# Performance work log

Measured on AMD Instinct MI355X. Metric: run time of the kernel, lower is better.

## Reference

```python
import math
import jax
import jax.numpy as jnp
from jax import lax

D_MODEL = 1024
BATCH = 4
SEQ = 8192
DEPTH = 4
DEC_BATCH = 16
DEC_SEQ = 32
PAST_LEN = 2048

CHUNK = 64
Q_BLOCK = 128
EPS = 1e-6
A_HEADS = 4
A_HEAD_DIM = 64
A_VDIM = 2 * A_HEAD_DIM
A_WIDTH = A_HEADS * A_VDIM
ROPE_DIM = A_HEAD_DIM // 4
ROPE_THETA = 500000.0
G_HEADS = 4
G_DK = 64
G_DV = 128
G_WIDTH = G_HEADS * G_DV
G_GATE_RANK = 16
G_GATE_TAU = 16.0
LRU_WIDTH = 512
LRU_BLOCKS = 8
LRU_BLOCK = LRU_WIDTH // LRU_BLOCKS
LRU_CONV = 4
LRU_C = 8.0
D_FF = 2816
FFN_CONV = 3
N_BRANCH = 3
PROJ_SPLITS = (2 * A_HEADS * A_HEAD_DIM, 2 * A_HEADS * A_HEAD_DIM, A_WIDTH, G_HEADS * G_DK, G_HEADS * G_DK, G_WIDTH, G_WIDTH, G_GATE_RANK, LRU_WIDTH, LRU_WIDTH)
PROJ_WIDTH = sum(PROJ_SPLITS)


def rmsnorm(x, g):
    xf = x.astype(jnp.float32)
    y = xf * lax.rsqrt(jnp.mean(xf * xf, axis=-1, keepdims=True) + EPS) * g.astype(jnp.float32)
    return y.astype(x.dtype)


def head_rmsnorm(o, g):
    return o * lax.rsqrt(jnp.mean(o * o, axis=-1, keepdims=True) + EPS) * g.astype(jnp.float32)


def split_cols(z, widths):
    outs = []
    start = 0
    for w in widths:
        outs.append(z[..., start:start + w])
        start += w
    return outs


def causal_dwconv(x, buf, w, b):
    width = w.shape[0]
    t = x.shape[1]
    xp = jnp.concatenate([buf.astype(x.dtype), x], axis=1)
    y = b
    for j in range(width):
        y = y + xp[:, j:j + t] * w[j]
    return y, xp[:, t:]


def rope(x, pos):
    half = ROPE_DIM // 2
    inv = ROPE_THETA ** (-jnp.arange(half, dtype=jnp.float32) / half)
    ang = pos[:, None] * inv[None, :]
    cos = jnp.cos(ang)[:, None, None, :]
    sin = jnp.sin(ang)[:, None, None, :]
    x1 = x[..., :half]
    x2 = x[..., half:ROPE_DIM]
    return jnp.concatenate([x1 * cos - x2 * sin, x2 * cos + x1 * sin, x[..., ROPE_DIM:]], axis=-1)


def diff_scores(q, k, v, mask, lam):
    s = jnp.einsum('bqhcd,bkhcd->bhcqk', q, k) * (A_HEAD_DIM ** -0.5)
    s = jnp.where(mask, s, -jnp.inf)
    p = jax.nn.softmax(s, axis=-1)
    p = p[:, :, 0] - lam * p[:, :, 1]
    return jnp.einsum('bhqk,bkhe->bqhe', p, v)


def diff_attention(q, k, v, q_pos, k_pos, lam):
    b, t, h, _, d = q.shape
    qc = q_pos // CHUNK
    kc = k_pos // CHUNK
    if t > Q_BLOCK and t % Q_BLOCK == 0:
        nb = t // Q_BLOCK
        qb = q.reshape(b, nb, Q_BLOCK, h, 2, d).swapaxes(0, 1)
        qcb = qc.reshape(nb, Q_BLOCK)

        def block(args):
            qi, qci = args
            return diff_scores(qi, k, v, kc[None, :] <= qci[:, None], lam)

        o = lax.map(block, (qb, qcb))
        return o.swapaxes(0, 1).reshape(b, t, h, v.shape[-1])
    return diff_scores(q, k, v, kc[None, :] <= qc[:, None], lam)


def gla_chunk(s0, q, k, v, la):
    L = q.shape[1]
    b_cum = jnp.cumsum(la, axis=1)
    inter = jnp.einsum('bthk,bhkv->bthv', q * jnp.exp(b_cum), s0)
    tri = jnp.tril(jnp.ones((L, L), dtype=bool))
    dif = b_cum[:, :, None] - b_cum[:, None, :]
    decay = jnp.exp(jnp.where(tri[None, :, :, None, None], dif, -jnp.inf))
    att = jnp.einsum('bthk,btshk,bshk->bhts', q, decay, k)
    intra = jnp.einsum('bhts,bshv->bthv', att, v)
    b_last = b_cum[:, -1]
    s_new = jnp.exp(b_last)[..., None] * s0 + jnp.einsum('bshk,bshv->bhkv', k * jnp.exp(b_last[:, None] - b_cum), v)
    return s_new, inter + intra


def gla(q, k, v, la, s0):
    b, t, h, _ = q.shape
    L = min(CHUNK, t)
    nc = t // L

    def to_blocks(a):
        return a.reshape(b, nc, L, h, a.shape[-1]).swapaxes(0, 1)

    def step(s, inp):
        qc, kc, vc, lc = inp
        return gla_chunk(s, qc, kc, vc, lc)

    s_fin, o = lax.scan(step, s0, (to_blocks(q), to_blocks(k), to_blocks(v), to_blocks(la)))
    return s_fin, o.swapaxes(0, 1).reshape(b, t, h, v.shape[-1])


def _lin_combine(e1, e2):
    a1, b1 = e1
    a2, b2 = e2
    return a1 * a2, a2 * b1 + b2


def rg_lru(xc, h0, wa, ba, wx, bx, lam):
    b, t, w = xc.shape
    xf = xc.astype(jnp.float32)
    xb = xf.reshape(b, t, LRU_BLOCKS, LRU_BLOCK)
    r = jax.nn.sigmoid(jnp.einsum('btni,nij->btnj', xb, wa.astype(jnp.float32)).reshape(b, t, w) + ba.astype(jnp.float32))
    i = jax.nn.sigmoid(jnp.einsum('btni,nij->btnj', xb, wx.astype(jnp.float32)).reshape(b, t, w) + bx.astype(jnp.float32))
    log_a = -LRU_C * r * jax.nn.softplus(-lam.astype(jnp.float32))
    a = jnp.exp(log_a)
    u = jnp.sqrt(-jnp.expm1(2.0 * log_a)) * (i * xf)
    a_cum, h_zero = lax.associative_scan(_lin_combine, (a, u), axis=1)
    h = a_cum * h0[:, None, :] + h_zero
    return h, h[:, -1]


def layer(x, l, k_past, v_past, s_gla, lru_buf, h_lru, ffn_buf, params):
    (norm_mix, w_in, lambda_qk, attn_subln, w_gla_gate2, b_gla_gate, gla_norm, lru_conv_w, lru_conv_b,
     lru_wa, lru_ba, lru_wx, lru_bx, lru_lambda, w_branch_attn, w_branch_gla, w_branch_lru, w_merge, b_merge,
     w_out, norm_ffn, w_ffn_gate, ffn_conv_w, ffn_conv_b, w_ffn_up, w_ffn_down) = params
    f32 = jnp.float32
    dt = x.dtype
    b, t, _ = x.shape
    p_len = k_past.shape[1]
    xn = rmsnorm(x, norm_mix)
    z = xn @ w_in
    aq, ak, av, gq, gk, gv, gr, ga, lx, lg = split_cols(z, PROJ_SPLITS)

    q_pos = p_len + jnp.arange(t, dtype=jnp.int32)
    k_pos = jnp.arange(p_len + t, dtype=jnp.int32)
    rp = q_pos.astype(f32)
    q = rope(aq.astype(f32).reshape(b, t, A_HEADS, 2, A_HEAD_DIM), rp)
    k = rope(ak.astype(f32).reshape(b, t, A_HEADS, 2, A_HEAD_DIM), rp)
    v = av.astype(f32).reshape(b, t, A_HEADS, A_VDIM)
    k_all = jnp.concatenate([k_past.astype(f32), k], axis=1)
    v_all = jnp.concatenate([v_past.astype(f32), v], axis=1)
    lam_init = 0.8 - 0.6 * math.exp(-0.3 * l)
    lq = lambda_qk.astype(f32)
    lam = jnp.exp(jnp.sum(lq[0] * lq[1])) - jnp.exp(jnp.sum(lq[2] * lq[3])) + lam_init
    o = diff_attention(q, k_all, v_all, q_pos, k_pos, lam)
    o = head_rmsnorm(o, attn_subln) * (1.0 - lam_init)
    y_attn = o.reshape(b, t, A_WIDTH).astype(dt) @ w_branch_attn

    gq_ = gq.astype(f32).reshape(b, t, G_HEADS, G_DK) * (G_DK ** -0.5)
    gk_ = gk.astype(f32).reshape(b, t, G_HEADS, G_DK)
    gv_ = gv.astype(f32).reshape(b, t, G_HEADS, G_DV)
    la = jax.nn.log_sigmoid((ga @ w_gla_gate2 + b_gla_gate).astype(f32)).reshape(b, t, G_HEADS, G_DK) / G_GATE_TAU
    s_new, go = gla(gq_, gk_, gv_, la, s_gla.astype(f32))
    go = head_rmsnorm(go, gla_norm) * jax.nn.silu(gr.astype(f32).reshape(b, t, G_HEADS, G_DV))
    y_gla = go.reshape(b, t, G_WIDTH).astype(dt) @ w_branch_gla

    xc, lru_buf_new = causal_dwconv(lx, lru_buf, lru_conv_w, lru_conv_b)
    h, h_last = rg_lru(xc, h_lru.astype(f32), lru_wa, lru_ba, lru_wx, lru_bx, lru_lambda)
    y_lru = (h * jax.nn.gelu(lg.astype(f32))).astype(dt) @ w_branch_lru

    g = jax.nn.sigmoid((xn @ w_merge + b_merge).astype(f32)).reshape(b, t, N_BRANCH, D_MODEL)
    merged = g[:, :, 0] * y_attn.astype(f32) + g[:, :, 1] * y_gla.astype(f32) + g[:, :, 2] * y_lru.astype(f32)
    x = x + merged.astype(dt) @ w_out

    hn = rmsnorm(x, norm_ffn)
    gu = hn @ w_ffn_gate
    gc, ffn_buf_new = causal_dwconv(gu, ffn_buf, ffn_conv_w, ffn_conv_b)
    f = jax.nn.gelu(gc.astype(f32)) * (hn @ w_ffn_up).astype(f32)
    x = x + f.astype(dt) @ w_ffn_down
    return x, (k.astype(dt), v.astype(dt), s_new.astype(dt), lru_buf_new, h_last.astype(dt), ffn_buf_new)


def trunk(x, cache_k, cache_v, st_gla, st_lru_conv, st_lru_h, st_ffn_conv, layer_params, norm_final):
    outs = [[], [], [], [], [], []]
    for l in range(DEPTH):
        p = tuple(w[l] for w in layer_params)
        x, new = layer(x, l, cache_k[l], cache_v[l], st_gla[l], st_lru_conv[l], st_lru_h[l], st_ffn_conv[l], p)
        for lst, a in zip(outs, new):
            lst.append(a)
    y = rmsnorm(x, norm_final)
    return y, [jnp.stack(lst) for lst in outs]


def setup_inputs(seed: int = 0) -> dict:
    key = jax.random.key(seed)
    ks = iter(list(jax.random.split(key, 64)))
    f32 = jnp.float32

    def nrm(shape, scale):
        return jax.random.normal(next(ks), shape, f32) * scale

    def gain(shape):
        return 1.0 + nrm(shape, 0.02)

    u = jax.random.uniform(next(ks), (DEPTH, LRU_WIDTH), f32, 0.9, 0.999)
    base = u ** (1.0 / LRU_C)
    lru_lambda = jnp.log(base) - jnp.log1p(-base)
    return {
        'x_prompt': nrm((BATCH, SEQ, D_MODEL), 1.0),
        'x_sample': nrm((DEC_BATCH, DEC_SEQ, D_MODEL), 1.0),
        'cache_attn_k': nrm((DEPTH, DEC_BATCH, PAST_LEN, A_HEADS, 2, A_HEAD_DIM), 1.0),
        'cache_attn_v': nrm((DEPTH, DEC_BATCH, PAST_LEN, A_HEADS, A_VDIM), 1.0),
        'state_gla': nrm((DEPTH, DEC_BATCH, G_HEADS, G_DK, G_DV), 1.0),
        'state_lru_conv': nrm((DEPTH, DEC_BATCH, LRU_CONV - 1, LRU_WIDTH), 1.0),
        'state_lru_h': nrm((DEPTH, DEC_BATCH, LRU_WIDTH), 0.5),
        'state_ffn_conv': nrm((DEPTH, DEC_BATCH, FFN_CONV - 1, D_FF), 1.0),
        'norm_mix': gain((DEPTH, D_MODEL)),
        'w_in': nrm((DEPTH, D_MODEL, PROJ_WIDTH), D_MODEL ** -0.5),
        'lambda_qk': nrm((DEPTH, 4, A_HEAD_DIM), 0.1),
        'attn_subln': gain((DEPTH, A_VDIM)),
        'w_gla_gate2': nrm((DEPTH, G_GATE_RANK, G_HEADS * G_DK), G_GATE_RANK ** -0.5),
        'b_gla_gate': nrm((DEPTH, G_HEADS * G_DK), 0.01),
        'gla_norm': gain((DEPTH, G_DV)),
        'lru_conv_w': nrm((DEPTH, LRU_CONV, LRU_WIDTH), 0.5),
# ... rest of the reference not shown
```

## Files before the change

### kernel.hip

```cpp
#include <hip/hip_runtime.h>
#include <hip/hip_cooperative_groups.h>
#include <cstdio>
namespace cg = cooperative_groups;

#define DI __device__ __forceinline__
typedef unsigned short u16;
using bf16x8 = __attribute__((ext_vector_type(8))) short;
using f32x4 = __attribute__((ext_vector_type(4))) float;
using u32x4 = __attribute__((ext_vector_type(4))) unsigned;
#define MFMA16(a, b, c) __builtin_amdgcn_mfma_f32_16x16x32_bf16((a), (b), (c), 0, 0, 0)

constexpr int DM = 1024, PB = 4, PT = 8192, SBT = 16, STT = 32, PAST = 2048, NL = 4;
constexpr int MP = PB * PT, MS = SBT * STT, MT = MP + MS;
constexpr int SKP = 2112;
constexpr int SKV = PAST + STT;
constexpr int DFF = 2816, PW = 4112, PWP = 4224;
constexpr int NGI = PB * 4 * 128 + SBT * 4;
constexpr int NLC = MP / 64 + SBT;
constexpr float EPS = 1e-6f;
constexpr float QSCALE = 0.125f * 1.4426950408889634f;
constexpr int LDK = 1088;

constexpr size_t W_IN = 0, W_MG = W_IN + (size_t)4096 * LDK, W_BR = W_MG + (size_t)3072 * LDK, W_OUT = W_BR + (size_t)3 * 1024 * 512,
                 W_FG = W_OUT + (size_t)1024 * 3072, W_FU = W_FG + (size_t)DFF * LDK, W_FD = W_FU + (size_t)DFF * LDK,
                 W_WA = W_FD + (size_t)1024 * DFF, W_WX = W_WA + 32768, W_LAYER = W_WX + 32768;

struct Params {
  const float* in[35];
  float* out;
  char* ws;
};

constexpr size_t al(size_t x) { return (x + 255) & ~(size_t)255; }
constexpr size_t O_WT = 0;
constexpr size_t O_ROPE = al(O_WT + W_LAYER * NL * 2);
constexpr size_t O_LAM = al(O_ROPE + 2 * 8192 * 8 * 4);
constexpr size_t O_BAR = al(O_LAM + 256);
constexpr size_t O_XN = al(O_BAR + 4096 * 4);
constexpr size_t O_REG = al(O_XN + (size_t)MT * LDK * 2);
constexpr size_t O_QB = O_REG;
constexpr size_t O_KB = al(O_QB + (size_t)MT * 512 * 2);
constexpr size_t O_KS = al(O_KB + (size_t)MP * 512 * 2);
constexpr size_t O_VT = al(O_KS + (size_t)SBT * SKP * 512 * 2);
constexpr size_t O_VTS = al(O_VT + (size_t)MP * 512 * 2);
constexpr size_t O_GQ = al(O_VTS + (size_t)SBT * SKP * 512 * 2);
constexpr size_t O_GK = al(O_GQ + (size_t)MT * 256 * 2);
constexpr size_t O_GV = al(O_GK + (size_t)MT * 256 * 2);
constexpr size_t O_GR = al(O_GV + (size_t)MT * 512 * 2);
constexpr size_t O_GA = al(O_GR + (size_t)MT * 512 * 2);
constexpr size_t O_LX = al(O_GA + (size_t)MT * 16 * 4);
constexpr size_t O_LG = al(O_LX + (size_t)MT * 512 * 4);
constexpr size_t O_KVT = al(O_LG + (size_t)MT * 512 * 2);
constexpr size_t O_DEC = al(O_KVT + (size_t)NGI * 8192 * 2);
constexpr size_t O_HL = al(O_DEC + (size_t)NGI * 64 * 4);
constexpr size_t O_PP = al(O_HL + (size_t)MT * 512 * 2);
constexpr size_t O_CA = al(O_PP + (size_t)MT * 512 * 2);
constexpr size_t O_CH = al(O_CA + (size_t)NLC * 512 * 4);
constexpr size_t O_HS = al(O_CH + (size_t)NLC * 512 * 4);
constexpr size_t O_OA = al(O_HS + (size_t)NLC * 512 * 4);
constexpr size_t O_OG = al(O_OA + (size_t)MT * 512 * 2);
constexpr size_t O_OL = al(O_OG + (size_t)MT * 512 * 2);
constexpr size_t O_END1 = al(O_OL + (size_t)MT * 512 * 2);
constexpr size_t O_YP = O_QB;
static_assert(O_YP + (size_t)MT * 3072 * 2 <= O_OA, "Y buffer overlaps live mixer outputs");
constexpr size_t O_GU = O_REG;
constexpr size_t O_FF = al(O_GU + (size_t)MT * DFF * 2);
constexpr size_t O_END2 = al(O_FF + (size_t)MT * DFF * 2);
constexpr size_t WS_NEED = O_END1 > O_END2 ? O_END1 : O_END2;

constexpr size_t Y_P = 0, Y_S = Y_P + (size_t)MP * 1024, K_P = Y_S + (size_t)MS * 1024, V_P = K_P + (size_t)NL * MP * 512,
                 GLA_P = V_P + (size_t)NL * MP * 512, LC_P = GLA_P + (size_t)NL * PB * 32768, LH_P = LC_P + (size_t)NL * PB * 3 * 512,
                 FC_P = LH_P + (size_t)NL * PB * 512, K_S = FC_P + (size_t)NL * PB * 2 * DFF, V_S = K_S + (size_t)NL * MS * 512,
                 GLA_S = V_S + (size_t)NL * MS * 512, LC_S = GLA_S + (size_t)NL * SBT * 32768, LH_S = LC_S + (size_t)NL * SBT * 3 * 512,
                 FC_S = LH_S + (size_t)NL * SBT * 512, OUT_TOTAL = FC_S + (size_t)NL * SBT * 2 * DFF;

DI int TID() { int t = threadIdx.x & 255; asm volatile("" : "+v"(t)); return t; }
DI int TID512() { int t = threadIdx.x; asm volatile("" : "+v"(t)); return t; }
DI u16 f2bf(float x) { __bf16 h = (__bf16)x; return __builtin_bit_cast(u16, h); }
DI float bf2f(u16 h) { return __uint_as_float(((unsigned)h) << 16); }
typedef __bf16 bf16v2_t __attribute__((ext_vector_type(2)));
typedef float f32v2_t __attribute__((ext_vector_type(2)));
DI unsigned pack2(float a, float b) { f32v2_t v = {a, b}; bf16v2_t r = __builtin_convertvector(v, bf16v2_t); return __builtin_bit_cast(unsigned, r); }
DI float sigmoidf_(float x) { return __builtin_amdgcn_rcpf(1.f + __expf(-x)); }
DI float gelu_tanh(float x) { float u = 0.7978845608028654f * (x + 0.044715f * x * x * x); return x * sigmoidf_(2.f * u); }
DI float softplusf_(float x) { return fmaxf(x, 0.f) + __logf(1.f + __expf(-fabsf(x))); }
DI float quad_max(float v) {
  auto a = __builtin_amdgcn_permlane16_swap(__float_as_uint(v), __float_as_uint(v), false, false);
  v = fmaxf(__uint_as_float(a[0]), __uint_as_float(a[1]));
  auto b = __builtin_amdgcn_permlane32_swap(__float_as_uint(v), __float_as_uint(v), false, false);
  return fmaxf(__uint_as_float(b[0]), __uint_as_float(b[1]));
}
DI float wave_sum(float v) {
  for (int o = 32; o > 0; o >>= 1) v += __shfl_xor(v, o);
  return v;
}

DI void gemm512(const u16* __restrict__ A, int lda, const u16* __restrict__ B, int ldb, int K, f32x4 (&acc)[8][4], char* smem) {
  const int tid = TID512(), lane = tid & 63, wid = tid >> 6, wr = wid >> 2, wc = wid & 3, fr = lane & 15, fq = lane >> 4;
  const int lrow = tid >> 3;
  const int gch = (tid & 7) ^ ((lrow >> 1) & 7);
  const unsigned aov = (unsigned)(lrow * lda + gch * 8);
  const unsigned bov = (unsigned)(lrow * ldb + gch * 8);
  const int soff = tid * 16;
  const int sw = (fr >> 1) & 7;
  const int aoff = (wr * 128 + fr) * 128, boff = 32768 + (wc * 64 + fr) * 128;
  const int nk = K >> 6;
  asm volatile("s_waitcnt vmcnt(0) lgkmcnt(0)" ::: "memory");
  __builtin_amdgcn_s_barrier();
#pragma unroll
  for (int i = 0; i < 4; ++i) {
    __builtin_amdgcn_global_load_lds((const unsigned*)((A + (size_t)i * 64 * lda) + aov), (unsigned*)(smem + soff + i * 8192), 16, 0, 0);
    __builtin_amdgcn_global_load_lds((const unsigned*)((B + (size_t)i * 64 * ldb) + bov), (unsigned*)(smem + 32768 + soff + i * 8192), 16, 0, 0);
  }
  asm volatile("s_waitcnt vmcnt(0)" ::: "memory");
  __builtin_amdgcn_s_barrier();
  for (int kt = 0; kt < nk; ++kt) {
    const int buf = kt & 1;
    if (kt + 1 < nk) {
      char* st = smem + (buf ^ 1) * 65536 + soff;
      const u16* An = A + (kt + 1) * 64;
      const u16* Bn = B + (kt + 1) * 64;
#pragma unroll
      for (int i = 0; i < 4; ++i) {
        __builtin_amdgcn_global_load_lds((const unsigned*)((An + (size_t)i * 64 * lda) + aov), (unsigned*)(st + i * 8192), 16, 0, 0);
        __builtin_amdgcn_global_load_lds((const unsigned*)((Bn + (size_t)i * 64 * ldb) + bov), (unsigned*)(st + 32768 + i * 8192), 16, 0, 0);
      }
    }
    const char* Sb = smem + buf * 65536;
#pragma unroll
    for (int ks = 0; ks < 2; ++ks) {
      const int co = ((ks * 4 + fq) ^ sw) << 4;
      bf16x8 bfr[4], af[8];
#pragma unroll
      for (int n = 0; n < 4; ++n) bfr[n] = *(const bf16x8*)(Sb + boff + n * 2048 + co);
#pragma unroll
      for (int m = 0; m < 8; ++m) af[m] = *(const bf16x8*)(Sb + aoff + m * 2048 + co);
      __builtin_amdgcn_sched_barrier(0);
#pragma unroll
      for (int m = 0; m < 8; ++m)
#pragma unroll
        for (int n = 0; n < 4; ++n) acc[m][n] = MFMA16(af[m], bfr[n], acc[m][n]);
      __builtin_amdgcn_sched_barrier(0);
    }
    asm volatile("s_waitcnt vmcnt(0) lgkmcnt(0)" ::: "memory");
    __builtin_amdgcn_s_barrier();
  }
}
DI void zero_acc8(f32x4 (&acc)[8][4]) {
#pragma unroll
  for (int m = 0; m < 8; ++m)
#pragma unroll
    for (int n = 0; n < 4; ++n) acc[m][n] = f32x4{0.f, 0.f, 0.f, 0.f};
}
#define EPI_IDS const int tid = TID512(), lane = tid & 63, wid = tid >> 6, wr = wid >> 2, wc = wid & 3, fr = lane & 15, fq = lane >> 4


constexpr int IMG_LD = 264;
constexpr int IMGF_LD = 260;
DI void img_barrier() { asm volatile("s_waitcnt vmcnt(0) lgkmcnt(0)" ::: "memory"); __builtin_amdgcn_s_barrier(); }
template <bool ROPE>
DI float epi_val(const f32x4 (&acc)[8][4], int m, int n, int j, const float* cs4, const float* sn4, int fr) {
  float v = acc[m][n][j];
  if (ROPE && n == 0) {
    const float pr = __shfl_xor(v, 8);
    v = (fr < 8) ? v * cs4[j] - pr * sn4[j] : v * cs4[j] + pr * sn4[j];
  }
  return v;
}
template <bool ROPE>
DI void img_put_bf16(const f32x4 (&acc)[8][4], char* smem, int rowoff, float scale, int prow0, const float* cosT) {
  EPI_IDS;
  u16* img = (u16*)smem + (wr * 128 + fq * 4 + rowoff) * IMG_LD + wc * 64 + fr;
#pragma unroll
  for (int m = 0; m < 8; ++m) {
    float cs4[4] = {0.f, 0.f, 0.f, 0.f}, sn4[4] = {0.f, 0.f, 0.f, 0.f};
    if (ROPE) {
#pragma unroll
      for (int j = 0; j < 4; ++j) { const int pos = prow0 + wr * 128 + m * 16 + fq * 4 + j; cs4[j] = cosT[pos * 8 + (fr & 7)]; sn4[j] = cosT[8192 * 8 + pos * 8 + (fr & 7)]; }
    }
#pragma unroll
    for (int n = 0; n < 4; ++n)
#pragma unroll
      for (int j = 0; j < 4; ++j) img[(m * 16 + j) * IMG_LD + n * 16] = f2bf(epi_val<ROPE>(acc, m, n, j, cs4, sn4, fr) * scale);
  }
}
DI void img_store_bf16(u16* dst, int ld, const char* smem, int rowoff) {
  const int tid = TID512();
#pragma unroll
  for (int q = 0; q < 16; ++q) {
    const int slot = tid + q * 512, row = slot >> 5, c16 = slot & 31;
    *(u32x4*)(dst + (size_t)row * ld + c16 * 8) = *(const u32x4*)(smem + (row + rowoff) * (IMG_LD * 2) + c16 * 16);
  }
}
DI void img_load_bf16(const u16* src, int ld, char* smem, int nrows, int rowoff) {
  for (int slot = TID512(); slot < nrows * 32; slot += 512) {
    const int row = slot >> 5, c16 = slot & 31;
    *(u32x4*)(smem + (row + rowoff) * (IMG_LD * 2) + c16 * 16) = *(const u32x4*)(src + (size_t)row * ld + c16 * 8);
  }
}
template <bool ROPE>
DI void imgf_put(const f32x4 (&acc)[8][4], int h, char* smem, int prow0, const float* cosT) {
  EPI_IDS;
  if (wr == h) {
    float* f = (float*)smem + (fq * 4) * IMGF_LD + wc * 64 + fr;
#pragma unroll
    for (int m = 0; m < 8; ++m) {
      float cs4[4] = {0.f, 0.f, 0.f, 0.f}, sn4[4] = {0.f, 0.f, 0.f, 0.f};
      if (ROPE) {
#pragma unroll
        for (int j = 0; j < 4; ++j) { const int pos = prow0 + wr * 128 + m * 16 + fq * 4 + j; cs4[j] = cosT[pos * 8 + (fr & 7)]; sn4[j] = cosT[8192 * 8 + pos * 8 + (fr & 7)]; }
      }
#pragma unroll
      for (int n = 0; n < 4; ++n)
#pragma unroll
        for (int j = 0; j < 4; ++j) f[(m * 16 + j) * IMGF_LD + n * 16] = epi_val<ROPE>(acc, m, n, j, cs4, sn4, fr);
    }
  }
}
template <bool ADD>
DI void imgf_store(float* dst, int ld, const char* smem) {
  const int tid = TID512();
  const unsigned o0 = (unsigned)((tid >> 6) * ld + (tid & 63) * 4);
  const char* src = smem + (tid >> 6) * (IMGF_LD * 4) + (tid & 63) * 16;
#pragma unroll
  for (int q = 0; q < 16; ++q) {
    if ((q & 3) == 0) asm volatile("" ::: "memory");
    float4 v = *(const float4*)(src + q * 8 * (IMGF_LD * 4));
    float4* d = (float4*)(dst + (o0 + (unsigned)(q * 8 * ld)));
    if (ADD) { const float4 x = *d; v.x += x.x; v.y += x.y; v.z += x.z; v.w += x.w; }
    *d = v;
  }
}
template <bool ADD, bool ROPE>
DI void tile_out_f32(const f32x4 (&acc)[8][4], float* dst, int ld, char* smem, int prow0, const float* cosT) {
#pragma unroll 1
  for (int h = 0; h < 2; ++h) {
    img_barrier();
    imgf_put<ROPE>(acc, h, smem, prow0, cosT);
    img_barrier();
    imgf_store<ADD>(dst + (size_t)h * 128 * ld, ld, smem);
  }
}
// ... 203 lines not shown
          } else {
            const int ck = col - 512;
            if (isS) {
              p.out[K_S + ((size_t)l * MS + (row - MP)) * 512 + ck] = v;
              KS[((size_t)b * SKP + PAST + t) * 512 + ck] = f2bf(v);
            } else {
              p.out[K_P + ((size_t)l * MP + row) * 512 + ck] = v;
              KB[(size_t)row * 512 + ck] = f2bf(v);
            }
          }
        }
    }
  } else if (nt < 6) {
    u16* VT = (u16*)(p.ws + O_VT);
    u16* VTS = (u16*)(p.ws + O_VTS);
#pragma unroll
    for (int m = 0; m < 8; ++m) {
      asm volatile("" ::: "memory");
#pragma unroll
      for (int n = 0; n < 4; ++n) {
        const int rowb = row0 + wr * 128 + m * 16 + fq * 4;
        const int cv = col0 - 1024 + wc * 64 + n * 16 + fr;
        const int h = cv >> 7, vd = cv & 127;
        int b, t;
        if (isS) { int rs = rowb - MP; b = rs >> 5; t = rs & 31; } else { b = rowb >> 13; t = rowb & 8191; }
#pragma unroll
        for (int j = 0; j < 4; ++j) {
          if (isS) p.out[V_S + ((size_t)l * MS + (rowb + j - MP)) * 512 + cv] = acc[m][n][j];
          else p.out[V_P + ((size_t)l * MP + rowb + j) * 512 + cv] = acc[m][n][j];
        }
        uint2 pk = {pack2(acc[m][n][0], acc[m][n][1]), pack2(acc[m][n][2], acc[m][n][3])};
        if (isS) *(uint2*)(VTS + ((size_t)(b * 4 + h) * 128 + vd) * SKP + PAST + t) = pk;
        else *(uint2*)(VT + ((size_t)(b * 4 + h) * 128 + vd) * PT + t) = pk;
      }
    }
  } else {
    u16* dst16 = nullptr; float* dst32 = nullptr; int ld = 512, cbase = 0; float scale = 1.f;
    if (nt == 6) { dst16 = (u16*)(p.ws + O_GQ); ld = 256; cbase = 1536; scale = 0.125f; }
    else if (nt == 7) { dst16 = (u16*)(p.ws + O_GK); ld = 256; cbase = 1792; }
    else if (nt < 10) { dst16 = (u16*)(p.ws + O_GV); cbase = 2048; }
    else if (nt < 12) { dst16 = (u16*)(p.ws + O_GR); cbase = 2560; }
    else if (nt < 14) { dst32 = (float*)(p.ws + O_LX); cbase = 3072; }
    else { dst16 = (u16*)(p.ws + O_LG); cbase = 3584; }
#pragma unroll
    for (int m = 0; m < 8; ++m) {
      asm volatile("" ::: "memory");
#pragma unroll
      for (int n = 0; n < 4; ++n)
#pragma unroll
        for (int j = 0; j < 4; ++j) {
          const int row = row0 + wr * 128 + m * 16 + fq * 4 + j;
          const int c = col0 + wc * 64 + n * 16 + fr - cbase;
          const float v = acc[m][n][j] * scale;
          if (dst16) dst16[(size_t)row * ld + c] = f2bf(v);
          else dst32[(size_t)row * ld + c] = v;
        }
    }
  }
}

DI void cache_conv_item(const Params& p, int l, int it, char* smem) {
  const int tid = TID();
  if (it < PB_KC) {
    const float* src = p.in[2] + (size_t)l * SBT * PAST * 512;
    u16* KS = (u16*)(p.ws + O_KS);
#pragma unroll
    for (int i = 0; i < 4; ++i) {
      size_t e = (size_t)it * 4096 + (size_t)(tid + i * 256) * 4;
      float4 v = *(const float4*)(src + e);
      size_t b = e / ((size_t)PAST * 512), r = e % ((size_t)PAST * 512);
      *(uint2*)(KS + b * SKP * 512 + r) = uint2{pack2(v.x, v.y), pack2(v.z, v.w)};
    }
    return;
  }
  it -= PB_KC;
  const int b = it / 256, r = it % 256, ptile = r / 8, ctile = r % 8;
  const float* src = p.in[3] + ((size_t)l * SBT + b) * PAST * 512;
  u16* VTS = (u16*)(p.ws + O_VTS);
  transpose_tile(src, 512, ptile * 64, ctile * 64, 64, VTS + (size_t)b * 512 * SKP, SKP, ctile * 64, (float*)smem);
}

DI int kswz(int key) { return (((key >> 3) & 3) << 2) | (key & 3); }

DI void attn_item(const Params& p, int l, int idx, char* smem) {
  const int tid = TID512(), lane = tid & 63, wid = tid >> 6, fr = lane & 15, fq = lane >> 4;
  bool isS; int b, h, cp;
  if (idx < 1024) {
    isS = false;
    const int r = idx >> 8, pos = idx & 255, q = pos >> 4, base = 63 - 16 * r;
    cp = (r & 1) ? base - 15 + q : base - q;
    b = (pos & 15) >> 2; h = pos & 3;
  } else { isS = true; const int s = idx - 1024; b = s >> 2; h = s & 3; cp = 0; }
  const int nkt = isS ? 33 : 2 * cp + 2;
  const int klen = isS ? SKV : nkt * 64;
  const int mykt = isS ? 33 : (wid < 4 ? 2 * cp + 1 : 2 * cp + 2);
  const u16* QB = (const u16*)(p.ws + O_QB);
  const u16* Kg = isS ? (const u16*)(p.ws + O_KS) + (size_t)b * SKP * 512 + h * 128 : (const u16*)(p.ws + O_KB) + (size_t)b * PT * 512 + h * 128;
  const int vstride = isS ? SKP : PT;
  const u16* Vg = (isS ? (const u16*)(p.ws + O_VTS) : (const u16*)(p.ws + O_VT)) + (size_t)(b * 4 + h) * 128 * vstride;
  const int qrow0 = isS ? MP + b * 32 : b * PT + cp * 128;
  const bool wactive = isS ? (wid < 2) : true;
  const int qrow = qrow0 + wid * 16 + fr;
  bf16x8 qf[2][2];
#pragma unroll
  for (int mp = 0; mp < 2; ++mp)
#pragma unroll
    for (int ks = 0; ks < 2; ++ks)
      qf[mp][ks] = wactive ? *(const bf16x8*)(QB + (size_t)qrow * 512 + h * 128 + mp * 64 + ks * 32 + fq * 8) : bf16x8{0, 0, 0, 0, 0, 0, 0, 0};
  f32x4 ot[2][8];
#pragma unroll
  for (int mp = 0; mp < 2; ++mp)
#pragma unroll
    for (int n = 0; n < 8; ++n) ot[mp][n] = f32x4{0.f, 0.f, 0.f, 0.f};
  float mrun[2] = {-INFINITY, -INFINITY}, lrun[2] = {0.f, 0.f};
  char* Ks = smem;
  char* Vs = smem + 32768;
  const int kkey = tid >> 4, vvd = tid >> 3;
  const int kgch = (tid & 15) ^ kswz(kkey);
  const int vgch = (tid & 7) ^ ((vvd >> 1) & 7);
  const int soff = tid * 16;
  asm volatile("s_waitcnt vmcnt(0) lgkmcnt(0)" ::: "memory");
  __builtin_amdgcn_s_barrier();
#pragma unroll
  for (int i = 0; i < 2; ++i) {
    __builtin_amdgcn_global_load_lds((const unsigned*)(Kg + (size_t)(kkey + i * 32) * 512 + kgch * 8), (unsigned*)(Ks + soff + i * 8192), 16, 0, 0);
    __builtin_amdgcn_global_load_lds((const unsigned*)(Vg + (size_t)(vvd + i * 64) * vstride + vgch * 8), (unsigned*)(Vs + soff + i * 8192), 16, 0, 0);
  }
  asm volatile("s_waitcnt vmcnt(0)" ::: "memory");
  asm volatile("" ::"v"(qf[0][0]), "v"(qf[0][1]), "v"(qf[1][0]), "v"(qf[1][1]));
  __builtin_amdgcn_s_barrier();
  for (int kt = 0; kt < nkt; ++kt) {
    const int buf = kt & 1;
    const bool more = kt + 1 < nkt;
    if (more) {
      const int nb = buf ^ 1;
#pragma unroll
      for (int i = 0; i < 2; ++i) {
        __builtin_amdgcn_global_load_lds((const unsigned*)(Kg + (size_t)((kt + 1) * 64 + kkey + i * 32) * 512 + kgch * 8), (unsigned*)(Ks + nb * 16384 + soff + i * 8192), 16, 0, 0);
        __builtin_amdgcn_global_load_lds((const unsigned*)(Vg + (size_t)(vvd + i * 64) * vstride + (kt + 1) * 64 + vgch * 8), (unsigned*)(Vs + nb * 16384 + soff + i * 8192), 16, 0, 0);
      }
    }
    const bool active = wactive && kt < mykt;
    if (active) {
      const char* Kb = Ks + buf * 16384;
      const char* Vb = Vs + buf * 16384;
      f32x4 st[2][4];
      {
        bf16x8 kf[2][4][2];
#pragma unroll
        for (int mp = 0; mp < 2; ++mp)
#pragma unroll
          for (int mt = 0; mt < 4; ++mt) {
            const int key = 32 * (mt >> 1) + 8 * (fr >> 2) + 4 * (mt & 1) + (fr & 3);
#pragma unroll
            for (int ks = 0; ks < 2; ++ks) kf[mp][mt][ks] = *(const bf16x8*)(Kb + key * 256 + (((mp * 8 + ks * 4 + fq) ^ kswz(key)) << 4));
          }
#pragma unroll
        for (int mp = 0; mp < 2; ++mp)
#pragma unroll
          for (int mt = 0; mt < 4; ++mt) {
            f32x4 a = MFMA16(kf[mp][mt][0], qf[mp][0], (f32x4{0.f, 0.f, 0.f, 0.f}));
            st[mp][mt] = MFMA16(kf[mp][mt][1], qf[mp][1], a);
          }
      }
      const bool needmask = (kt + 1) * 64 > klen;
#pragma unroll
      for (int mp = 0; mp < 2; ++mp) {
        if (needmask) {
#pragma unroll
          for (int mt = 0; mt < 4; ++mt)
#pragma unroll
            for (int j = 0; j < 4; ++j) {
              const int key = kt * 64 + 32 * (mt >> 1) + 8 * fq + 4 * (mt & 1) + j;
              if (key >= klen) st[mp][mt][j] = -INFINITY;
            }
        }
        float mx = -INFINITY;
#pragma unroll
        for (int mt = 0; mt < 4; ++mt)
#pragma unroll
          for (int j = 0; j < 4; ++j) mx = fmaxf(mx, st[mp][mt][j]);
        mx = quad_max(mx);
        const float mold = mrun[mp];
        const float mnew = fmaxf(mold, mx);
        mrun[mp] = mnew;
        float ps = 0.f;
#pragma unroll
        for (int mt = 0; mt < 4; ++mt)
#pragma unroll
          for (int j = 0; j < 4; ++j) { float e = __builtin_amdgcn_exp2f(st[mp][mt][j] - mnew); st[mp][mt][j] = e; ps += e; }
        if (__any(mnew > mold)) {
          const float alpha = __builtin_amdgcn_exp2f(mold - mnew);
          lrun[mp] *= alpha;
#pragma unroll
          for (int n = 0; n < 8; ++n) { ot[mp][n][0] *= alpha; ot[mp][n][1] *= alpha; ot[mp][n][2] *= alpha; ot[mp][n][3] *= alpha; }
        }
        lrun[mp] += ps;
      }
      bf16x8 pf[2][2];
#pragma unroll
      for (int mp = 0; mp < 2; ++mp)
#pragma unroll
        for (int s = 0; s < 2; ++s) {
          uint4 u = {pack2(st[mp][2 * s][0], st[mp][2 * s][1]), pack2(st[mp][2 * s][2], st[mp][2 * s][3]),
                     pack2(st[mp][2 * s + 1][0], st[mp][2 * s + 1][1]), pack2(st[mp][2 * s + 1][2], st[mp][2 * s + 1][3])};
          pf[mp][s] = __builtin_bit_cast(bf16x8, u);
        }
#pragma unroll
      for (int nh = 0; nh < 2; ++nh) {
        bf16x8 vf[4][2];
#pragma unroll
        for (int n = 0; n < 4; ++n) {
          const int vd = (nh * 4 + n) * 16 + fr;
#pragma unroll
          for (int s = 0; s < 2; ++s) vf[n][s] = *(const bf16x8*)(Vb + vd * 128 + (((s * 4 + fq) ^ ((vd >> 1) & 7)) << 4));
        }
#pragma unroll
        for (int n = 0; n < 4; ++n)
#pragma unroll
          for (int s = 0; s < 2; ++s) {
            ot[0][nh * 4 + n] = MFMA16(vf[n][s], pf[0][s], ot[0][nh * 4 + n]);
            ot[1][nh * 4 + n] = MFMA16(vf[n][s], pf[1][s], ot[1][nh * 4 + n]);
          }
      }
    }
    asm volatile("s_waitcnt vmcnt(0) lgkmcnt(0)" ::: "memory");
    __builtin_amdgcn_s_barrier();
  }
  if (wactive) {
    float l0 = lrun[0], l1 = lrun[1];
    l0 += __shfl_xor(l0, 16); l0 += __shfl_xor(l0, 32);
    l1 += __shfl_xor(l1, 16); l1 += __shfl_xor(l1, 32);
    const float lam = ((const float*)(p.ws + O_LAM))[l];
    const float lam_init = 0.8f - 0.6f * __expf(-0.3f * (float)l);
    const float i0 = 1.f / l0, i1 = lam / l1;
    float ss = 0.f;
#pragma unroll
    for (int n = 0; n < 8; ++n)
#pragma unroll
      for (int j = 0; j < 4; ++j) { float o = ot[0][n][j] * i0 - ot[1][n][j] * i1; ot[0][n][j] = o; ss += o * o; }
    ss += __shfl_xor(ss, 16); ss += __shfl_xor(ss, 32);
    const float rs = rsqrtf(ss * (1.f / 128.f) + EPS) * (1.f - lam_init);
    const float* g = p.in[11] + (size_t)l * 128;
    u16* OA = (u16*)(p.ws + O_OA) + (size_t)qrow * 512 + h * 128;
#pragma unroll
    for (int n = 0; n < 8; ++n) {
      const int vd = n * 16 + fq * 4;
      float4 gg = *(const float4*)(g + vd);
      *(uint2*)(OA + vd) = uint2{pack2(ot[0][n][0] * rs * gg.x, ot[0][n][1] * rs * gg.y), pack2(ot[0][n][2] * rs * gg.z, ot[0][n][3] * rs * gg.w)};
    }
  }
}

constexpr int LP = 72;
constexpr int BCS = 68;
DI void gla_decode(int gi, bool& isS, int& b, int& h, int& c, int& row0, int& Lc) {
  if (gi < PB * 4 * 128) { isS = false; c = gi & 127; h = (gi >> 7) & 3; b = gi >> 9; row0 = b * PT + c * 64; Lc = 64; }
  else { isS = true; int s = gi - PB * 4 * 128; b = s >> 2; h = s & 3; c = 0; row0 = MP + b * 32; Lc = 32; }
}
DI void gla_bcum(const Params& p, int l, int row0, int Lc, int h, float* bc, float* tot, float* gas) {
  const int tid = TID(), kd = tid & 63, tq = tid >> 6;
  const float* W2 = p.in[12] + (size_t)l * 16 * 256 + h * 64 + kd;
  const float b2 = p.in[13][(size_t)l * 256 + h * 64 + kd];
  const float* GA = (const float*)(p.ws + O_GA);
  {
    const int r = tid >> 2, part = tid & 3;
    float4 v = {0.f, 0.f, 0.f, 0.f};
    if (r < Lc) v = *(const float4*)(GA + (size_t)(row0 + r) * 16 + part * 4);
    *(float4*)(gas + r * 16 + part * 4) = v;
  }
  float w[16];
#pragma unroll
  for (int r = 0; r < 16; ++r) w[r] = W2[r * 256];
  __syncthreads();
  float run = 0.f;
#pragma unroll
  for (int i = 0; i < 16; ++i) {
    const int t = tq * 16 + i;
    const float4* ga = (const float4*)(gas + t * 16);
    const float4 g0 = ga[0], g1 = ga[1], g2 = ga[2], g3 = ga[3];
    const float x = b2 + g0.x * w[0] + g0.y * w[1] + g0.z * w[2] + g0.w * w[3] + g1.x * w[4] + g1.y * w[5] + g1.z * w[6] + g1.w * w[7] +
                    g2.x * w[8] + g2.y * w[9] + g2.z * w[10] + g2.w * w[11] + g3.x * w[12] + g3.y * w[13] + g3.z * w[14] + g3.w * w[15];
    const float la = (t < Lc) ? -softplusf_(-x) * (1.f / 16.f) : 0.f;
    run += la;
    bc[t * BCS + kd] = run;
  }
  tot[tq * 64 + kd] = run;
  __syncthreads();
  float off = 0.f;
  for (int g = 0; g < tq; ++g) off += tot[g * 64 + kd];
#pragma unroll
  for (int i = 0; i < 16; ++i) bc[(tq * 16 + i) * BCS + kd] += off;
  __syncthreads();
}
DI void gla_load_vt(const Params& p, int row0, int Lc, int h, u16* vt) {
  const int tid = TID(), s = tid & 63, cg4 = tid >> 6;
  const u16* GV = (const u16*)(p.ws + O_GV) + (size_t)(row0 + s) * 512 + h * 128;
  u32x4 v[4];
#pragma unroll
  for (int i = 0; i < 4; ++i) v[i] = (s < Lc) ? *(const u32x4*)(GV + (cg4 + 4 * i) * 8) : u32x4{0u, 0u, 0u, 0u};
#pragma unroll
  for (int i = 0; i < 4; ++i) {
    const int vd0 = (cg4 + 4 * i) * 8;
#pragma unroll
    for (int e = 0; e < 4; ++e) {
      vt[(vd0 + 2 * e) * LP + s] = (u16)(v[i][e] & 0xffffu);
      vt[(vd0 + 2 * e + 1) * LP + s] = (u16)(v[i][e] >> 16);
// ... 580 lines not shown
__device__ __forceinline__ unsigned xb_add(unsigned* p, unsigned v) { return __hip_atomic_fetch_add(p, v, __ATOMIC_RELAXED, __HIP_MEMORY_SCOPE_AGENT); }
__device__ __forceinline__ unsigned xb_xcc_id() { return (unsigned)__builtin_amdgcn_s_getreg((3 << 11) | 20) & 0xFu; }
#define XB_SPIN(cond, bar) do { unsigned _sp = 0; while (cond) { __builtin_amdgcn_s_sleep(1); \
    if ((++_sp & 255u) == 0u) { if (xb_ld(&(bar)[XB_TMO])) break; if (_sp > XB_SPIN_CAP) { atomicAdd(&(bar)[XB_TMO], 1u); break; } } } } while (0)

struct XcdBarrier {
    unsigned* bar; unsigned x;
    volatile LAS unsigned* st;
};

__device__ __forceinline__ XcdBarrier xcd_barrier_post(unsigned* bar, volatile LAS unsigned* st) {
    XcdBarrier b; b.bar = bar; b.x = xb_xcc_id(); b.st = st;
    if (threadIdx.x == 0) (void)xb_add(&bar[XB_XCNT(b.x)], 1u);
    return b;
}
__device__ __forceinline__ void xcd_barrier_complete(unsigned* bar, unsigned x, unsigned& nloc, unsigned& nx) {
    const unsigned G = gridDim.x * gridDim.y * gridDim.z;
    unsigned sum, cnt, mine, sp = 0u;
    for (;;) {
        sum = 0u; cnt = 0u; mine = 0u;
#pragma unroll
        for (unsigned j = 0; j < 16; ++j) { const unsigned c = xb_ld(&bar[XB_XCNT(j)]); sum += c; cnt += (c > 0u) ? 1u : 0u; mine = (j == x) ? c : mine; }
        if (sum == G) break;
        __builtin_amdgcn_s_sleep(1);
        if ((++sp & 255u) == 0u) { if (xb_ld(&bar[XB_TMO])) break; if (sp > XB_SPIN_CAP) { atomicAdd(&bar[XB_TMO], 1u); break; } }
    }
    nloc = mine > 0u ? mine : 1u; nx = cnt > 0u ? cnt : 1u;
}

__device__ __forceinline__ void xcd_barrier(const XcdBarrier& b) {
    asm volatile("s_waitcnt vmcnt(0)" ::: "memory");
    __syncthreads();
    if (threadIdx.x == 0) {
        unsigned* bar = b.bar;
        __builtin_amdgcn_s_waitcnt(0);
        unsigned nloc = b.st[0], nx = b.st[1];
        if (nloc == 0u) { xcd_barrier_complete(bar, b.x, nloc, nx); b.st[0] = nloc; b.st[1] = nx; }
        const unsigned old = xb_add(&bar[XB_XSUB(b.x)], 1u);
        const unsigned gen = old / nloc;
        if (old + 1u == (gen + 1u) * nloc) {
            __builtin_amdgcn_fence(__ATOMIC_RELEASE, "agent");
            asm volatile("s_waitcnt vmcnt(0)" ::: "memory");
            const unsigned og = xb_add(&bar[XB_TOP], 1u);
            const unsigned tg = og / nx;
            if (og + 1u == (tg + 1u) * nx) xb_add(&bar[XB_TOPGEN], 1u);
            else XB_SPIN(xb_ld(&bar[XB_TOPGEN]) == tg, bar);
            __builtin_amdgcn_fence(__ATOMIC_ACQUIRE, "agent");
            xb_add(&bar[XB_XGEN(b.x)], 1u);
            asm volatile("s_waitcnt vmcnt(0)" ::: "memory");
        } else {
            XB_SPIN(xb_ld(&bar[XB_XGEN(b.x)]) == gen, bar);
            __builtin_amdgcn_fence(__ATOMIC_ACQUIRE, "agent");
            asm volatile("s_waitcnt vmcnt(0)" ::: "memory");
        }
    }
    __syncthreads();
}


#ifndef ONLY
#define ONLY -1
#endif
constexpr int HALF_LDS = 73728;
constexpr int SMEM_BYTES = 2 * HALF_LDS;
#define VB() (2 * B + (TID512() >> 8))
#define HS() (smem + (TID512() >> 8) * HALF_LDS)
__global__ void __launch_bounds__(512, 2) mega(Params p) {
  cg::grid_group grid = cg::this_grid();
  extern __shared__ __attribute__((aligned(16))) char smem[];
  const int G = gridDim.x, B = blockIdx.x;
  __shared__ __attribute__((aligned(16))) unsigned xb_words[4];
  if (threadIdx.x < 4) xb_words[threadIdx.x] = 0u;
  __syncthreads();
  const XcdBarrier xb = xcd_barrier_post((unsigned*)(p.ws + O_BAR), (volatile LAS unsigned*)xb_words);
  const int vG = 2 * G;
  if (ONLY < 0 || ONLY == 0) for (int it = VB(); it < PREP_ITEMS; it += vG) prep_item(p, it, HS());
  grid.sync();
  for (int l = 0; l < NL; ++l) {
    const u16* W = (const u16*)(p.ws + O_WT) + (size_t)l * W_LAYER;
    if (ONLY < 0 || ONLY == 1) norm_phase(p, l, 0, B, G, smem);
    xcd_barrier(xb);
    if (ONLY < 0 || ONLY == 2) { int mt, nt; for (int k = 0; xcd_tile(B, G, k, 130, 16, mt, nt); ++k) projin_tile(p, l, mt, nt, smem); for (int it = VB(); it < PB_KC + PB_VC; it += vG) cache_conv_item(p, l, it, HS()); }
    xcd_barrier(xb);
    if (ONLY < 0 || ONLY == 3) for (int it = B; it < 1024 + 64; it += G) attn_item(p, l, it, smem);
    if (ONLY < 0 || ONLY == 13) for (int it = VB(); it < NGI; it += vG) gla1_item(p, l, it, HS());
    if (ONLY < 0 || ONLY == 14) for (int it = VB(); it < L1_ITEMS; it += vG) lru1_item(p, l, it, HS());
    xcd_barrier(xb);
    if (ONLY < 0 || ONLY == 4) for (int it = VB(); it < G2_ITEMS + L2_ITEMS; it += vG) { if (it < G2_ITEMS) gla2_item(p, l, it); else lru2_item(p, l, it - G2_ITEMS); }
    xcd_barrier(xb);
    if (ONLY < 0 || ONLY == 5) { for (int it = VB(); it < NGI; it += vG) gla3_item(p, l, it, HS()); for (int it = VB(); it < L3_ITEMS; it += vG) lru3_item(p, it); }
    xcd_barrier(xb);
    if (ONLY < 0 || ONLY == 6) { int mt, nt; for (int k = 0; xcd_tile(B, G, k, 130, 12, mt, nt); ++k) ybr_tile(p, l, mt, nt, smem); }
    xcd_barrier(xb);
    if (ONLY < 0 || ONLY == 7) { int mt, nt; for (int k = 0; xcd_tile(B, G, k, 130, 12, mt, nt); ++k) gate_tile(p, l, mt, nt, smem); }
    xcd_barrier(xb);
    if (ONLY < 0 || ONLY == 8) resid_phase(p, (const u16*)(p.ws + O_YP), 3072, W + W_OUT, B, G, smem);
    xcd_barrier(xb);
    if (ONLY < 0 || ONLY == 9) norm_phase(p, l, 1, B, G, smem);
    xcd_barrier(xb);
    if (ONLY < 0 || ONLY == 10) { int mt, nt; for (int k = 0; xcd_tile(B, G, k, 130, 11, mt, nt); ++k) ffgate_tile(p, l, mt, nt, smem); }
    xcd_barrier(xb);
    if (ONLY < 0 || ONLY == 11) { int mt, nt; for (int k = 0; xcd_tile(B, G, k, 130, 11, mt, nt); ++k) ffup_tile(p, l, mt, nt, smem); }
    xcd_barrier(xb);
    if (ONLY < 0 || ONLY == 12) resid_phase(p, (const u16*)(p.ws + O_FF), DFF, W + W_FD, B, G, smem);
    xcd_barrier(xb);
  }
  if (ONLY < 0 || ONLY == 15) norm_phase(p, 0, 2, B, G, smem);
}

extern "C" void kernel_launch(void* const* d_in, const int* in_sizes, int n_in, void* d_out, int out_size, void* d_ws, size_t ws_size,
                              hipStream_t stream) {
  static int grid_blocks = 0;
  if (!grid_blocks) {
    int dev = 0, cus = 0, per = 0;
    (void)hipGetDevice(&dev);
    (void)hipDeviceGetAttribute(&cus, hipDeviceAttributeMultiprocessorCount, dev);
    (void)hipFuncSetAttribute((const void*)mega, hipFuncAttributeMaxDynamicSharedMemorySize, SMEM_BYTES);
    (void)hipOccupancyMaxActiveBlocksPerMultiprocessor(&per, mega, 512, SMEM_BYTES);
    if (per < 1) per = 1;
    grid_blocks = cus;
  }
  if (ws_size < WS_NEED) fprintf(stderr, "workspace too small: %zu < %zu\n", ws_size, (size_t)WS_NEED);
  Params p{};
  for (int i = 0; i < 35; ++i) p.in[i] = (const float*)d_in[i];
  p.out = (float*)d_out;
  p.ws = (char*)d_ws;
  (void)hipMemsetAsync((char*)d_ws + O_BAR, 0, XCD_BAR_WORDS * sizeof(unsigned), stream);
  void* args[] = {&p};
  hipError_t e = hipLaunchCooperativeKernel((void*)mega, dim3(grid_blocks), dim3(512), args, SMEM_BYTES, stream);
  if (e != hipSuccess) fprintf(stderr, "cooperative launch failed: %s (grid %d)\n", hipGetErrorString(e), grid_blocks);
}
```

Before: 12.83 ms.

## Software-pipeline attention QK/PV, rebalance attention work split, relax LDS barrier waits

The attention inner loop is restructured so the QK^T product and softmax for the next key tile run alongside the PV product of the current tile. K loads are prefetched two tiles ahead and V loads one tile ahead. The attention work assignment is rewritten for a 256-block grid so that long and short causal chunks, plus the decode items, are paired across blocks to balance load. The gemm and image barriers also drop the vmcnt(0) wait and keep only lgkmcnt(0), which could let pending global loads cross the barrier if any depend on it.

```diff
diff --git a/kernel.hip b/kernel.hip
--- a/kernel.hip
+++ b/kernel.hip
@@ -105,7 +105,7 @@
   const int sw = (fr >> 1) & 7;
   const int aoff = (wr * 128 + fr) * 128, boff = 32768 + (wc * 64 + fr) * 128;
   const int nk = K >> 6;
-  asm volatile("s_waitcnt vmcnt(0) lgkmcnt(0)" ::: "memory");
+  asm volatile("s_waitcnt lgkmcnt(0)" ::: "memory");
   __builtin_amdgcn_s_barrier();
 #pragma unroll
   for (int i = 0; i < 4; ++i) {
@@ -157,7 +157,7 @@
 
 constexpr int IMG_LD = 264;
 constexpr int IMGF_LD = 260;
-DI void img_barrier() { asm volatile("s_waitcnt vmcnt(0) lgkmcnt(0)" ::: "memory"); __builtin_amdgcn_s_barrier(); }
+DI void img_barrier() { asm volatile("s_waitcnt lgkmcnt(0)" ::: "memory"); __builtin_amdgcn_s_barrier(); }
 template <bool ROPE>
 DI float epi_val(const f32x4 (&acc)[8][4], int m, int n, int j, const float* cs4, const float* sn4, int fr) {
   float v = acc[m][n][j];
@@ -527,15 +527,8 @@
 
 DI int kswz(int key) { return (((key >> 3) & 3) << 2) | (key & 3); }
 
-DI void attn_item(const Params& p, int l, int idx, char* smem) {
+DI void attn_item(const Params& p, int l, bool isS, int b, int h, int cp, char* smem) {
   const int tid = TID512(), lane = tid & 63, wid = tid >> 6, fr = lane & 15, fq = lane >> 4;
-  bool isS; int b, h, cp;
-  if (idx < 1024) {
-    isS = false;
-    const int r = idx >> 8, pos = idx & 255, q = pos >> 4, base = 63 - 16 * r;
-    cp = (r & 1) ? base - 15 + q : base - q;
-    b = (pos & 15) >> 2; h = pos & 3;
-  } else { isS = true; const int s = idx - 1024; b = s >> 2; h = s & 3; cp = 0; }
   const int nkt = isS ? 33 : 2 * cp + 2;
   const int klen = isS ? SKV : nkt * 64;
   const int mykt = isS ? 33 : (wid < 4 ? 2 * cp + 1 : 2 * cp + 2);
@@ -564,93 +557,117 @@
   const int kgch = (tid & 15) ^ kswz(kkey);
   const int vgch = (tid & 7) ^ ((vvd >> 1) & 7);
   const int soff = tid * 16;
+  auto issue_k = [&](int kt) {
+#pragma unroll
+    for (int i = 0; i < 2; ++i)
+      __builtin_amdgcn_global_load_lds((const unsigned*)(Kg + (size_t)(kt * 64 + kkey + i * 32) * 512 + kgch * 8), (unsigned*)(Ks + (kt & 1) * 16384 + soff + i * 8192), 16, 0, 0);
+  };
+  auto issue_v = [&](int kt) {
+#pragma unroll
+    for (int i = 0; i < 2; ++i)
+      __builtin_amdgcn_global_load_lds((const unsigned*)(Vg + (size_t)(vvd + i * 64) * vstride + kt * 64 + vgch * 8), (unsigned*)(Vs + (kt & 1) * 16384 + soff + i * 8192), 16, 0, 0);
+  };
+  auto qk_tile = [&](int kt, f32x4 (&st)[2][4]) {
+    const char* Kb = Ks + (kt & 1) * 16384;
+    bf16x8 kf[2][4][2];
+#pragma unroll
+    for (int mp = 0; mp < 2; ++mp)
+#pragma unroll
+      for (int mt = 0; mt < 4; ++mt) {
+        const int key = 32 * (mt >> 1) + 8 * (fr >> 2) + 4 * (mt & 1) + (fr & 3);
+#pragma unroll
+        for (int ks = 0; ks < 2; ++ks) kf[mp][mt][ks] = *(const bf16x8*)(Kb + key * 256 + (((mp * 8 + ks * 4 + fq) ^ kswz(key)) << 4));
+      }
+#pragma unroll
+    for (int mp = 0; mp < 2; ++mp)
+#pragma unroll
+      for (int mt = 0; mt < 4; ++mt) {
+        f32x4 a = MFMA16(kf[mp][mt][0], qf[mp][0], (f32x4{0.f, 0.f, 0.f, 0.f}));
+        st[mp][mt] = MFMA16(kf[mp][mt][1], qf[mp][1], a);
+      }
+    if ((kt + 1) * 64 > klen) {
+      asm volatile("" ::: "memory");
+#pragma unroll
+      for (int mp = 0; mp < 2; ++mp)
+#pragma unroll
+        for (int mt = 0; mt < 4; ++mt)
+#pragma unroll
+          for (int j = 0; j < 4; ++j) {
+            const int key = kt * 64 + 32 * (mt >> 1) + 8 * fq + 4 * (mt & 1) + j;
+            if (key >= klen) st[mp][mt][j] = -INFINITY;
+          }
+    }
+  };
+  auto softmax_tile = [&](f32x4 (&st)[2][4], bf16x8 (&pfn)[2][2], float (&alpha)[2], float (&psum)[2], bool (&moved)[2]) {
+#pragma unroll
+    for (int mp = 0; mp < 2; ++mp) {
+      float mx = -INFINITY;
+#pragma unroll
+      for (int mt = 0; mt < 4; ++mt)
+#pragma unroll
+        for (int j = 0; j < 4; ++j) mx = fmaxf(mx, st[mp][mt][j]);
+      mx = quad_max(mx);
+      const float mold = mrun[mp];
+      const float mnew = fmaxf(mold, mx);
+      mrun[mp] = mnew;
+      float ps = 0.f;
+#pragma unroll
+      for (int mt = 0; mt < 4; ++mt)
+#pragma unroll
+        for (int j = 0; j < 4; ++j) { float e = __builtin_amdgcn_exp2f(st[mp][mt][j] - mnew); st[mp][mt][j] = e; ps += e; }
+      psum[mp] = ps;
+      moved[mp] = __any(mnew > mold);
+      alpha[mp] = __builtin_amdgcn_exp2f(mold - mnew);
+#pragma unroll
+      for (int s = 0; s < 2; ++s) {
+        uint4 u = {pack2(st[mp][2 * s][0], st[mp][2 * s][1]), pack2(st[mp][2 * s][2], st[mp][2 * s][3]),
+                   pack2(st[mp][2 * s + 1][0], st[mp][2 * s + 1][1]), pack2(st[mp][2 * s + 1][2], st[mp][2 * s + 1][3])};
+        pfn[mp][s] = __builtin_bit_cast(bf16x8, u);
+      }
+    }
+  };
+  auto apply_scale = [&](const float (&alpha)[2], const float (&psum)[2], const bool (&moved)[2]) {
+#pragma unroll
+    for (int mp = 0; mp < 2; ++mp) {
+      if (moved[mp]) {
+        lrun[mp] *= alpha[mp];
+#pragma unroll
+        for (int n = 0; n < 8; ++n) { ot[mp][n][0] *= alpha[mp]; ot[mp][n][1] *= alpha[mp]; ot[mp][n][2] *= alpha[mp]; ot[mp][n][3] *= alpha[mp]; }
+      }
+      lrun[mp] += psum[mp];
+    }
+  };
   asm volatile("s_waitcnt vmcnt(0) lgkmcnt(0)" ::: "memory");
   __builtin_amdgcn_s_barrier();
-#pragma unroll
-  for (int i = 0; i < 2; ++i) {
-    __builtin_amdgcn_global_load_lds((const unsigned*)(Kg + (size_t)(kkey + i * 32) * 512 + kgch * 8), (unsigned*)(Ks + soff + i * 8192), 16, 0, 0);
-    __builtin_amdgcn_global_load_lds((const unsigned*)(Vg + (size_t)(vvd + i * 64) * vstride + vgch * 8), (unsigned*)(Vs + soff + i * 8192), 16, 0, 0);
-  }
+  issue_k(0); issue_v(0);
+  if (nkt > 1) issue_k(1);
   asm volatile("s_waitcnt vmcnt(0)" ::: "memory");
   asm volatile("" ::"v"(qf[0][0]), "v"(qf[0][1]), "v"(qf[1][0]), "v"(qf[1][1]));
   __builtin_amdgcn_s_barrier();
-  for (int kt = 0; kt < nkt; ++kt) {
-    const int buf = kt & 1;
-    const bool more = kt + 1 < nkt;
-    if (more) {
-      const int nb = buf ^ 1;
-#pragma unroll
-      for (int i = 0; i < 2; ++i) {
-        __builtin_amdgcn_global_load_lds((const unsigned*)(Kg + (size_t)((kt + 1) * 64 + kkey + i * 32) * 512 + kgch * 8), (unsigned*)(Ks + nb * 16384 + soff + i * 8192), 16, 0, 0);
-        __builtin_amdgcn_global_load_lds((const unsigned*)(Vg + (size_t)(vvd + i * 64) * vstride + (kt + 1) * 64 + vgch * 8), (unsigned*)(Vs + nb * 16384 + soff + i * 8192), 16, 0, 0);
-      }
-    }
-    const bool active = wactive && kt < mykt;
-    if (active) {
-      const char* Kb = Ks + buf * 16384;
-      const char* Vb = Vs + buf * 16384;
-      f32x4 st[2][4];
-      {
-        bf16x8 kf[2][4][2];
-#pragma unroll
-        for (int mp = 0; mp < 2; ++mp)
-#pragma unroll
-          for (int mt = 0; mt < 4; ++mt) {
-            const int key = 32 * (mt >> 1) + 8 * (fr >> 2) + 4 * (mt & 1) + (fr & 3);
-#pragma unroll
-            for (int ks = 0; ks < 2; ++ks) kf[mp][mt][ks] = *(const bf16x8*)(Kb + key * 256 + (((mp * 8 + ks * 4 + fq) ^ kswz(key)) << 4));
-          }
-#pragma unroll
-        for (int mp = 0; mp < 2; ++mp)
-#pragma unroll
-          for (int mt = 0; mt < 4; ++mt) {
-            f32x4 a = MFMA16(kf[mp][mt][0], qf[mp][0], (f32x4{0.f, 0.f, 0.f, 0.f}));
-            st[mp][mt] = MFMA16(kf[mp][mt][1], qf[mp][1], a);
-          }
-      }
-      const bool needmask = (kt + 1) * 64 > klen;
-#pragma unroll
-      for (int mp = 0; mp < 2; ++mp) {
-        if (needmask) {
-#pragma unroll
-          for (int mt = 0; mt < 4; ++mt)
-#pragma unroll
-            for (int j = 0; j < 4; ++j) {
-              const int key = kt * 64 + 32 * (mt >> 1) + 8 * fq + 4 * (mt & 1) + j;
-              if (key >= klen) st[mp][mt][j] = -INFINITY;
-            }
-        }
-        float mx = -INFINITY;
-#pragma unroll
-        for (int mt = 0; mt < 4; ++mt)
-#pragma unroll
-          for (int j = 0; j < 4; ++j) mx = fmaxf(mx, st[mp][mt][j]);
-        mx = quad_max(mx);
-        const float mold = mrun[mp];
-        const float mnew = fmaxf(mold, mx);
-        mrun[mp] = mnew;
-        float ps = 0.f;
-#pragma unroll
-        for (int mt = 0; mt < 4; ++mt)
-#pragma unroll
-          for (int j = 0; j < 4; ++j) { float e = __builtin_amdgcn_exp2f(st[mp][mt][j] - mnew); st[mp][mt][j] = e; ps += e; }
-        if (__any(mnew > mold)) {
-          const float alpha = __builtin_amdgcn_exp2f(mold - mnew);
-          lrun[mp] *= alpha;
-#pragma unroll
-          for (int n = 0; n < 8; ++n) { ot[mp][n][0] *= alpha; ot[mp][n][1] *= alpha; ot[mp][n][2] *= alpha; ot[mp][n][3] *= alpha; }
-        }
-        lrun[mp] += ps;
-      }
-      bf16x8 pf[2][2];
-#pragma unroll
-      for (int mp = 0; mp < 2; ++mp)
-#pragma unroll
-        for (int s = 0; s < 2; ++s) {
-          uint4 u = {pack2(st[mp][2 * s][0], st[mp][2 * s][1]), pack2(st[mp][2 * s][2], st[mp][2 * s][3]),
-                     pack2(st[mp][2 * s + 1][0], st[mp][2 * s + 1][1]), pack2(st[mp][2 * s + 1][2], st[mp][2 * s + 1][3])};
-          pf[mp][s] = __builtin_bit_cast(bf16x8, u);
-        }
+  bf16x8 pf[2][2];
+#pragma unroll
+  for (int mp = 0; mp < 2; ++mp)
+#pragma unroll
+    for (int s = 0; s < 2; ++s) pf[mp][s] = bf16x8{0, 0, 0, 0, 0, 0, 0, 0};
+  if (wactive) {
+    f32x4 st[2][4];
+    float alpha[2], psum[2]; bool moved[2];
+    qk_tile(0, st);
+    softmax_tile(st, pf, alpha, psum, moved);
+    apply_scale(alpha, psum, moved);
+  }
+  asm volatile("s_waitcnt lgkmcnt(0)" ::: "memory");
+  __builtin_amdgcn_s_barrier();
+  for (int j = 0; j < nkt; ++j) {
+    if (j + 2 < nkt) issue_k(j + 2);
+    if (j + 1 < nkt) issue_v(j + 1);
+    const bool doPV = wactive && j < mykt;
+    const bool doQK = wactive && j + 1 < mykt;
+    f32x4 st[2][4];
+    bf16x8 pfn[2][2];
+    float alpha[2] = {1.f, 1.f}, psum[2] = {0.f, 0.f}; bool moved[2] = {false, false};
+    auto pv_tile = [&]() {
+      const char* Vb = Vs + (j & 1) * 16384;
 #pragma unroll
       for (int nh = 0; nh < 2; ++nh) {
         bf16x8 vf[4][2];
@@ -668,6 +685,18 @@
             ot[1][nh * 4 + n] = MFMA16(vf[n][s], pf[1][s], ot[1][nh * 4 + n]);
           }
       }
+    };
+    if (doQK) {
+      qk_tile(j + 1, st);
+      pv_tile();
+      softmax_tile(st, pfn, alpha, psum, moved);
+      apply_scale(alpha, psum, moved);
+#pragma unroll
+      for (int mp = 0; mp < 2; ++mp)
+#pragma unroll
+        for (int s = 0; s < 2; ++s) pf[mp][s] = pfn[mp][s];
+    } else if (doPV) {
+      pv_tile();
     }
     asm volatile("s_waitcnt vmcnt(0) lgkmcnt(0)" ::: "memory");
     __builtin_amdgcn_s_barrier();
@@ -1414,7 +1443,21 @@
     xcd_barrier(xb);
     if (ONLY < 0 || ONLY == 2) { int mt, nt; for (int k = 0; xcd_tile(B, G, k, 130, 16, mt, nt); ++k) projin_tile(p, l, mt, nt, smem); for (int it = VB(); it < PB_KC + PB_VC; it += vG) cache_conv_item(p, l, it, HS()); }
     xcd_barrier(xb);
-    if (ONLY < 0 || ONLY == 3) for (int it = B; it < 1024 + 64; it += G) attn_item(p, l, it, smem);
+    if (ONLY < 0 || ONLY == 3) {
+      for (int k = 0; k < (G == 256 ? 5 : (1088 + G - 1) / G); ++k) {
+        bool isS = false; int bh = 0, cp = 0; bool have = true;
+        if (G == 256) {
+          const int q = B >> 4; bh = B & 15;
+          if (k == 0) cp = 63 - q; else if (k == 1) cp = 32 + q; else if (k == 2) cp = 31 - q;
+          else if (k == 3) { if (q <= 11) cp = q + 4; else { isS = true; bh = (q - 12) * 16 + (B & 15); } }
+          else { if (q >= 12) cp = q - 12; else have = false; }
+        } else {
+          const int it = B + k * G;
+          if (it >= 1088) have = false; else if (it < 1024) { cp = it >> 4; bh = it & 15; } else { isS = true; bh = it - 1024; }
+        }
+        if (have) attn_item(p, l, isS, isS ? (bh >> 2) : (bh >> 2), bh & 3, cp, smem);
+      }
+    }
     if (ONLY < 0 || ONLY == 13) for (int it = VB(); it < NGI; it += vG) gla1_item(p, l, it, HS());
     if (ONLY < 0 || ONLY == 14) for (int it = VB(); it < L1_ITEMS; it += vG) lru1_item(p, l, it, HS());
     xcd_barrier(xb);
```

After: 12.67 ms. No clear change (-1.2%).
